# Optimization experiments

Measured on AMD Instinct MI355X. Metric: run time of the kernel, lower is better.

## Reference

```python
"""Hybrid decoder trunk: DEPTH layers of a Griffin-style parallel-branch hybrid block.

Each layer:
  h = RMSNorm(x)
  z = h @ W_in   (single combined projection; columns partitioned among all branches and the branch gates)
  branch A: chunked causal gMLP spatial gating (chunks of 128, 4 channel groups, lower-triangular 128x128 W_s)
  branch B: conv(4) -> RG-LRU (block-diagonal gates, a_t = sigmoid(L)^(8 r_t)) times GeLU gate branch
  branch C: sliding-window (128) GQA with QK-norm, partial rotary (first 16 of 64 dims, theta 5e5), per-head sinks
  branch D: 4-head cross-attention into 256 memory tokens (QK-norm, no rotary)
  each branch -> D_MODEL via its block of W_branch; merged as sum_b sigmoid(gate_b(h)) * p_b; then W_out; residual add
  x = x + W2 relu(W1 RMSNorm(x))^2   (squared-ReLU MLP, hidden 4*D_MODEL)

Inputs: x (BATCH, SEQ, D_MODEL), mem (BATCH, 256, D_MODEL), per-layer weights stacked on a leading DEPTH axis.
Output: (BATCH, SEQ, D_MODEL).
"""
import jax, jax.numpy as jnp
from jax import lax
import numpy as np

D_MODEL = 1024
BATCH = 2
SEQ = 8192
DEPTH = 4

N_MEM = 256
EPS = 1e-6
N_BRANCH = 4
BRANCH_W = D_MODEL // 2
GM_W = BRANCH_W
GM_GROUPS = 4
GM_CHUNK = 128
LRU_W = BRANCH_W
LRU_BLOCKS = 8
LRU_CONV = 4
LRU_C = 8.0
HEAD_DIM = 64
SWA_HEADS = BRANCH_W // HEAD_DIM
SWA_KV = 2
WINDOW = 128
ROPE_THETA = 500000.0
ROT_DIM = HEAD_DIM // 4
XA_HEADS = 4
XA_DIM = BRANCH_W // XA_HEADS
D_FF = 4 * D_MODEL

IN_SIZES = [2 * GM_W, 2 * LRU_W, SWA_HEADS * HEAD_DIM, SWA_KV * HEAD_DIM, SWA_KV * HEAD_DIM,
            XA_HEADS * XA_DIM, N_BRANCH * D_MODEL]
D_IN = sum(IN_SIZES)
IN_SPLITS = [int(v) for v in np.cumsum(IN_SIZES)[:-1]]


def rmsnorm(x, g):
    xf = x.astype(jnp.float32)
    y = xf * lax.rsqrt(jnp.mean(xf * xf, axis=-1, keepdims=True) + EPS)
    return (y * g.astype(jnp.float32)).astype(x.dtype)


def rope_tables(seq):
    pos = jnp.arange(seq, dtype=jnp.float32)
    inv = ROPE_THETA ** (-jnp.arange(0, ROT_DIM, 2, dtype=jnp.float32) / ROT_DIM)
    ang = pos[:, None] * inv[None, :]
    return jnp.cos(ang), jnp.sin(ang)


def partial_rope(x, cos, sin):
    xf = x.astype(jnp.float32)
    half = ROT_DIM // 2
    x1, x2, xp = xf[..., :half], xf[..., half:ROT_DIM], xf[..., ROT_DIM:]
    c = cos[None, :, None, :]
    s = sin[None, :, None, :]
    out = jnp.concatenate([x1 * c - x2 * s, x2 * c + x1 * s, xp], axis=-1)
    return out.astype(x.dtype)


def gmlp_branch(z, v_gain, ws, bs):
    B, S, _ = z.shape
    z = jax.nn.gelu(z)
    u, v = jnp.split(z, 2, axis=-1)
    v = rmsnorm(v, v_gain)
    nc = S // GM_CHUNK
    v = v.reshape(B, nc, GM_CHUNK, GM_GROUPS, GM_W // GM_GROUPS)
    causal = jnp.tril(jnp.ones((GM_CHUNK, GM_CHUNK), dtype=bool))
    w = jnp.where(causal[None], ws, jnp.zeros_like(ws))
    s = jnp.einsum('gts,bnsgc->bntgc', w, v) + bs.T[:, :, None]
    return u * s.reshape(B, S, GM_W)


def rglru_branch(z, conv_w, conv_b, wr, br, wi, bi, lam):
    B, S, _ = z.shape
    xb, gb = jnp.split(z, 2, axis=-1)
    xp = jnp.pad(xb, ((0, 0), (LRU_CONV - 1, 0), (0, 0)))
    xc = conv_b + xp[:, 0:S] * conv_w[0]
    for k in range(1, LRU_CONV):
        xc = xc + xp[:, k:k + S] * conv_w[k]
    xh = xc.reshape(B, S, LRU_BLOCKS, LRU_W // LRU_BLOCKS)
    r_gate = jax.nn.sigmoid(jnp.einsum('bshi,hij->bshj', xh, wr).reshape(B, S, LRU_W) + br)
    i_gate = jax.nn.sigmoid(jnp.einsum('bshi,hij->bshj', xh, wi).reshape(B, S, LRU_W) + bi)
    log_a = -LRU_C * r_gate.astype(jnp.float32) * jax.nn.softplus(-lam.astype(jnp.float32))
    a = jnp.exp(log_a)
    mult = jnp.sqrt(-jnp.expm1(2.0 * log_a))
    b_in = xc.astype(jnp.float32) * i_gate.astype(jnp.float32) * mult

    def combine(lhs, rhs):
        a1, b1 = lhs
        a2, b2 = rhs
        return a1 * a2, a2 * b1 + b2

    _, h = lax.associative_scan(combine, (a, b_in), axis=1)
    return jax.nn.gelu(gb) * h.astype(gb.dtype)


def swa_branch(q, k, v, q_gain, k_gain, sinks, cos, sin):
    B, S, _ = q.shape
    G = SWA_HEADS // SWA_KV
    nb = S // WINDOW
    q = partial_rope(rmsnorm(q.reshape(B, S, SWA_HEADS, HEAD_DIM), q_gain), cos, sin)
    k = partial_rope(rmsnorm(k.reshape(B, S, SWA_KV, HEAD_DIM), k_gain), cos, sin)
    v = v.reshape(B, S, SWA_KV, HEAD_DIM)
    qb = q.reshape(B, nb, WINDOW, SWA_KV, G, HEAD_DIM)
    kb = k.reshape(B, nb, WINDOW, SWA_KV, HEAD_DIM)
    vb = v.reshape(B, nb, WINDOW, SWA_KV, HEAD_DIM)
    pad = ((0, 0), (1, 0), (0, 0), (0, 0), (0, 0))
    kk = jnp.concatenate([jnp.pad(kb, pad)[:, :-1], kb], axis=2)
    vv = jnp.concatenate([jnp.pad(vb, pad)[:, :-1], vb], axis=2)
    scores = jnp.einsum('bnikgd,bnjkd->bnkgij', qb, kk).astype(jnp.float32) * (HEAD_DIM ** -0.5)
    qi = jnp.arange(WINDOW)[:, None]
    kj = jnp.arange(2 * WINDOW)[None, :]
    diff = qi + WINDOW - kj
    band = (diff >= 0) & (diff < WINDOW)
    first_ok = (jnp.arange(nb)[:, None, None] > 0) | (kj[None] >= WINDOW)
    valid = band[None] & first_ok
    scores = jnp.where(valid[None, :, None, None], scores, -jnp.inf)
    sink = sinks.astype(jnp.float32).reshape(SWA_KV, G)[None, None, :, :, None, None]
    m = jnp.maximum(jnp.max(scores, axis=-1, keepdims=True), sink)
    p = jnp.exp(scores - m)
    p = p / (jnp.sum(p, axis=-1, keepdims=True) + jnp.exp(sink - m))
    o = jnp.einsum('bnkgij,bnjkd->bnikgd', p.astype(vv.dtype), vv)
    return o.reshape(B, S, SWA_HEADS * HEAD_DIM)


def cross_branch(q, mem_n, w_kv, q_gain, k_gain):
    B, S, _ = q.shape
    M = mem_n.shape[1]
    q = rmsnorm(q.reshape(B, S, XA_HEADS, XA_DIM), q_gain)
    k, v = jnp.split(mem_n @ w_kv, 2, axis=-1)
    k = rmsnorm(k.reshape(B, M, XA_HEADS, XA_DIM), k_gain)
    v = v.reshape(B, M, XA_HEADS, XA_DIM)
    s = jnp.einsum('bshd,bmhd->bhsm', q, k).astype(jnp.float32) * (XA_DIM ** -0.5)
    p = jax.nn.softmax(s, axis=-1)
    o = jnp.einsum('bhsm,bmhd->bshd', p.astype(v.dtype), v)
    return o.reshape(B, S, XA_HEADS * XA_DIM)


def setup_inputs(seed: int = 0) -> dict:
    key = jax.random.key(seed)
    ks = jax.random.split(key, 32)
    f32 = jnp.float32
    nrm = lambda k, shape, scale: jax.random.normal(k, shape, f32) * scale
    gain = lambda k, shape: 1.0 + 0.01 * jax.random.normal(k, shape, f32)
    L = DEPTH
    a_c = jax.random.uniform(ks[12], (L, LRU_W), f32, 0.9, 0.999)
    a0 = a_c ** (1.0 / LRU_C)
    lam = jnp.log(a0) - jnp.log1p(-a0)
    return {
        "x": nrm(ks[0], (BATCH, SEQ, D_MODEL), 1.0),
        "mem": nrm(ks[1], (BATCH, N_MEM, D_MODEL), 1.0),
        "norm_mix": gain(ks[2], (L, D_MODEL)),
        "norm_mem": gain(ks[3], (L, D_MODEL)),
        "norm_mlp": gain(ks[4], (L, D_MODEL)),
        "w_in": nrm(ks[5], (L, D_MODEL, D_IN), D_MODEL ** -0.5),
        "b_gate": nrm(ks[6], (L, N_BRANCH, D_MODEL), 0.01),
        "gm_v_gain": gain(ks[7], (L, GM_W)),
        "gm_ws": nrm(ks[8], (L, GM_GROUPS, GM_CHUNK, GM_CHUNK), GM_CHUNK ** -0.5),
        "gm_bs": gain(ks[9], (L, GM_GROUPS, GM_CHUNK)),
        "lru_conv_w": nrm(ks[10], (L, LRU_CONV, LRU_W), LRU_CONV ** -0.5),
        "lru_conv_b": nrm(ks[11], (L, LRU_W), 0.01),
        "lru_wr": nrm(ks[13], (L, LRU_BLOCKS, LRU_W // LRU_BLOCKS, LRU_W // LRU_BLOCKS), (LRU_W // LRU_BLOCKS) ** -0.5),
        "lru_br": nrm(ks[14], (L, LRU_W), 0.01),
        "lru_wi": nrm(ks[15], (L, LRU_BLOCKS, LRU_W // LRU_BLOCKS, LRU_W // LRU_BLOCKS), (LRU_W // LRU_BLOCKS) ** -0.5),
        "lru_bi": nrm(ks[16], (L, LRU_W), 0.01),
        "lru_lambda": lam,
        "swa_q_gain": gain(ks[17], (L, HEAD_DIM)),
        "swa_k_gain": gain(ks[18], (L, HEAD_DIM)),
        "swa_sinks": nrm(ks[19], (L, SWA_HEADS), 0.5),
        "w_mem_kv": nrm(ks[20], (L, D_MODEL, 2 * XA_HEADS * XA_DIM), D_MODEL ** -0.5),
        "xa_q_gain": gain(ks[21], (L, XA_DIM)),
        "xa_k_gain": gain(ks[22], (L, XA_DIM)),
        "w_branch": nrm(ks[23], (L, N_BRANCH, BRANCH_W, D_MODEL), BRANCH_W ** -0.5),
        "w_out": nrm(ks[24], (L, D_MODEL, D_MODEL), D_MODEL ** -0.5),
        "w_ff1": nrm(ks[25], (L, D_MODEL, D_FF), D_MODEL ** -0.5),
        "w_ff2": nrm(ks[26], (L, D_FF, D_MODEL), D_FF ** -0.5),
    }


def reference(x, mem, norm_mix, norm_mem, norm_mlp, w_in, b_gate, gm_v_gain, gm_ws, gm_bs,
              lru_conv_w, lru_conv_b, lru_wr, lru_br, lru_wi, lru_bi, lru_lambda,
              swa_q_gain, swa_k_gain, swa_sinks, w_mem_kv, xa_q_gain, xa_k_gain,
              w_branch, w_out, w_ff1, w_ff2):
    B, S, D = x.shape
    cos, sin = rope_tables(S)
    for l in range(DEPTH):
        h = rmsnorm(x, norm_mix[l])
        z = h @ w_in[l]
        z_gm, z_lru, q_s, k_s, v_s, q_x, z_gate = jnp.split(z, IN_SPLITS, axis=-1)
        mem_n = rmsnorm(mem, norm_mem[l])
        o_gm = gmlp_branch(z_gm, gm_v_gain[l], gm_ws[l], gm_bs[l])
        o_lru = rglru_branch(z_lru, lru_conv_w[l], lru_conv_b[l], lru_wr[l], lru_br[l],
                             lru_wi[l], lru_bi[l], lru_lambda[l])
        o_swa = swa_branch(q_s, k_s, v_s, swa_q_gain[l], swa_k_gain[l], swa_sinks[l], cos, sin)
        o_xa = cross_branch(q_x, mem_n, w_mem_kv[l], xa_q_gain[l], xa_k_gain[l])
        o = jnp.stack([o_gm, o_lru, o_swa, o_xa], axis=2)
        p = jnp.einsum('bsnc,ncd->bsnd', o, w_branch[l])
        g = jax.nn.sigmoid(z_gate.reshape(B, S, N_BRANCH, D) + b_gate[l])
        x = x + jnp.sum(g * p, axis=2) @ w_out[l]
        h = rmsnorm(x, norm_mlp[l])
        x = x + jnp.square(jax.nn.relu(h @ w_ff1[l])) @ w_ff2[l]
    return x
```

## Files before the change

### kernel.hip

```cpp
#include <hip/hip_runtime.h>
#include <hip/hip_cooperative_groups.h>
#include <cstdio>
#include <cstdint>
namespace cg = cooperative_groups;

#define LAS __attribute__((address_space(3)))
#define GAS __attribute__((address_space(1)))
typedef unsigned short bf16_t;
typedef short bf16x8 __attribute__((ext_vector_type(8)));
typedef float f32x4 __attribute__((ext_vector_type(4)));
typedef unsigned u32x4 __attribute__((ext_vector_type(4)));
typedef unsigned u32x2 __attribute__((ext_vector_type(2)));

constexpr int M = 16384, D = 1024, DIN = 7424, NZA = 3328, NZG = 4096, FF = 4096, DEPTH = 4, NO = 2048;
constexpr float EPS = 1e-6f;
constexpr size_t MiB = 1u << 20;
constexpr size_t WS_CTL = 0, CTL_ZERO_BYTES = 64 * 1024;
constexpr size_t WS_WIN = 2 * MiB, WS_WBR = 17 * MiB, WS_WOUT = 21 * MiB, WS_WFF1 = 23 * MiB, WS_WFF2 = 31 * MiB, WS_WKV = 39 * MiB;
constexpr size_t WS_MEMN = 47 * MiB, WS_MEMKV = 48 * MiB, WS_SSQ = 52 * MiB, WS_CARRY = 53 * MiB, WS_XB = 54 * MiB;
constexpr size_t WS_ZA = 86 * MiB, WS_S = 86 * MiB, WS_MB = 150 * MiB, WS_ZG = 190 * MiB, WS_O = 318 * MiB, WS_LY = 382 * MiB, WS_LP = 414 * MiB, WS_MEMK = 446 * MiB, WS_MEMVT = 448 * MiB, WS_SPL = 450 * MiB, WS_END = 451 * MiB;
static_assert(WS_ZA + (size_t)M * NZA * 2 <= WS_ZG && WS_MB + (size_t)M * D * 2 <= WS_ZG && WS_WIN + (size_t)DIN * D * 2 <= WS_WBR, "ws map");

constexpr int LDS_BYTES = 147456, MISC_OFF = LDS_BYTES - 256;

__device__ __forceinline__ float bf2f(bf16_t h) { return __uint_as_float((unsigned)h << 16); }
__device__ __forceinline__ unsigned f2bf(float f) { unsigned u = __float_as_uint(f); return (u + 0x7fffu + ((u >> 16) & 1u)) >> 16; }
__device__ __forceinline__ unsigned pk2(float lo, float hi) { return f2bf(lo) | (f2bf(hi) << 16); }
__device__ __forceinline__ unsigned cvt_pk_bf16(float lo, float hi) { unsigned r; asm volatile("v_cvt_pk_bf16_f32 %0, %1, %2" : "=v"(r) : "v"(lo), "v"(hi)); return r; }
#define UNPACK8(VV, f, o) do { (f)[(o) + 0] = __uint_as_float((VV)[0] << 16); (f)[(o) + 1] = __uint_as_float((VV)[0] & 0xffff0000u); (f)[(o) + 2] = __uint_as_float((VV)[1] << 16); (f)[(o) + 3] = __uint_as_float((VV)[1] & 0xffff0000u); \
    (f)[(o) + 4] = __uint_as_float((VV)[2] << 16); (f)[(o) + 5] = __uint_as_float((VV)[2] & 0xffff0000u); (f)[(o) + 6] = __uint_as_float((VV)[3] << 16); (f)[(o) + 7] = __uint_as_float((VV)[3] & 0xffff0000u); } while (0)
#define PACK8(f, o) ((u32x4){pk2((f)[(o) + 0], (f)[(o) + 1]), pk2((f)[(o) + 2], (f)[(o) + 3]), pk2((f)[(o) + 4], (f)[(o) + 5]), pk2((f)[(o) + 6], (f)[(o) + 7])})
__device__ __forceinline__ float gelu_t(float x) { const float u = 0.7978845608028654f * (x + 0.044715f * x * x * x); return x * __builtin_amdgcn_rcpf(1.f + __expf(-2.f * u)); }
__device__ __forceinline__ float sigmoid_f(float x) { return __builtin_amdgcn_rcpf(1.f + __expf(-x)); }
__device__ __forceinline__ float row_rstd(const float* ssq, int row) {
    const f32x4* p = (const f32x4*)(ssq + (size_t)row * 16);
    const f32x4 a = p[0], b = p[1], c = p[2], d = p[3];
    const float s = (((a.x + a.y) + (a.z + a.w)) + ((b.x + b.y) + (b.z + b.w))) + (((c.x + c.y) + (c.z + c.w)) + ((d.x + d.y) + (d.z + d.w)));
    return rsqrtf(s * (1.f / 1024.f) + EPS);
}
#define LDS_WAIT() asm volatile("s_waitcnt lgkmcnt(0)" ::: "memory")
__device__ __forceinline__ int opaque_tid() { int t = threadIdx.x; asm volatile("" : "+v"(t)); return t; }

namespace pg8 {
constexpr int BM = 256, BK = 64, HALF = 128, HTB = HALF * BK * 2, STAGE_BYTES = 8 * HTB, NXCD = 8, WGM = 8;
__host__ __device__ __forceinline__ int lds_byte(int r, int c) { const int st = (r >> 4) * 2 + (c >> 5), rr = r & 15, cc = c & 31, ob = rr * 64 + cc * 2; return st * 1024 + (ob ^ (((ob >> 9) & 1) << 5)); }
__host__ __device__ __forceinline__ void stage_rc(int b, int& R, int& C) { const int st = b / 1024, sb = b % 1024, swz = sb ^ (((sb >> 9) & 1) << 5); R = (st >> 1) * 16 + swz / 64; C = (st & 1) * 32 + (swz % 64) / 2; }
__host__ __device__ __forceinline__ int perm32(int rho) { const int n = rho >> 4, i = rho & 15; return 8 * (i >> 2) + 4 * n + (i & 3); }

struct Unit { int pm, pn, b; };
struct Gemm { const bf16_t* A; const bf16_t* Bt; };

struct SchedStd {
    int nM, nN, nwg, G, c; size_t as, bs;
    __device__ void init(int M_, int N_, int G_, int c_, int lda, int ldb) { nM = M_ / BM; nN = N_ / BM; nwg = nM * nN; G = G_; c = c_; as = (size_t)BM * lda * 2; bs = (size_t)BM * ldb * 2; }
    __device__ bool tile(long L, Unit& u) const {
        if (L >= nwg) return false;
        int wgid = (int)L; { const int q = nwg / NXCD, r = nwg % NXCD, xcd = wgid % NXCD, off = wgid / NXCD; wgid = (xcd < r ? xcd * (q + 1) : r * (q + 1) + (xcd - r) * q) + off; }
        const int nig = WGM * nN, gid = wgid / nig, fm = gid * WGM, gsz = (nM - fm) < WGM ? (nM - fm) : WGM;
        u.pm = fm + ((wgid % nig) % gsz); u.pn = (wgid % nig) / gsz; u.b = 0; return true;
    }
    __device__ bool next(int i, Unit& u) const { return tile((long)i * G + c, u); }
    __device__ size_t aoff(const Unit& u) const { return (size_t)u.pm * as; }
    __device__ size_t boff(const Unit& u) const { return (size_t)u.pn * bs; }
};
struct SchedMerge {
    SchedStd t;
    __device__ bool next(int i, Unit& u) const { if (!t.tile((long)(i >> 2) * t.G + t.c, u)) return false; u.b = i & 3; return true; }
    __device__ size_t aoff(const Unit& u) const { return (size_t)u.pm * t.as + (size_t)u.b * 1024; }
    __device__ size_t boff(const Unit& u) const { return (size_t)u.pn * t.bs + (size_t)u.b * 1024; }
};
struct SchedKV {
    int c;
    __device__ bool next(int i, Unit& u) const { if (i > 0 || c >= 32) return false; u.b = c >> 3; u.pm = (c & 7) >> 2; u.pn = c & 3; return true; }
    __device__ size_t aoff(const Unit& u) const { return (size_t)u.pm * 256 * 1024 * 2; }
    __device__ size_t boff(const Unit& u) const { return ((size_t)u.b * 1024 + (size_t)u.pn * 256) * 1024 * 2; }
};

struct EpiZ {
    static constexpr bool PERM = true, KEEPS = false;
    bf16_t* za; bf16_t* zg; const float* ssq; const float* bgate;
    __device__ __forceinline__ void operator()(const f32x4 (&acc)[2][2][4][2], const Unit& u, int wr, int wc, int fr, int fq) const {
        const int row0 = u.pm * BM + wr * 64 + fr, pn = u.pn;
        bf16_t* base; int ldc, colt, mode;
        if (pn < 13) { base = za; ldc = NZA; colt = pn * 256; mode = (pn < 4 || pn == 6 || pn == 7) ? 1 : 0; }
        else { base = zg; ldc = NZG; colt = (pn - 13) * 256; mode = 2; }
        const int col0 = colt + wc * 32 + 8 * fq;
        f32x4 bv[2][2];
#pragma unroll
        for (int bj = 0; bj < 2; ++bj)
#pragma unroll
            for (int n = 0; n < 2; ++n) bv[bj][n] = (mode == 2) ? *(const f32x4*)(bgate + col0 + bj * HALF + 4 * n) : (f32x4){0.f, 0.f, 0.f, 0.f};
#pragma unroll
        for (int ai = 0; ai < 2; ++ai) {
            float rsm[4];
#pragma unroll
            for (int m = 0; m < 4; ++m) rsm[m] = row_rstd(ssq, row0 + ai * HALF + m * 16);
            asm volatile("" ::: "memory");
#pragma unroll
            for (int m = 0; m < 4; ++m) {
                const int row = row0 + ai * HALF + m * 16; const float rs = rsm[m];
                bf16_t* rowp = base + (size_t)row * ldc + col0;
#pragma unroll
                for (int bj = 0; bj < 2; ++bj) {
// ... 218 lines not shown
#undef PG8_SB
#undef PG8_STAGE
#undef PG8_LDA
#undef PG8_LDB
#undef PG8_MMA
#undef PG8_WAIT_V
#undef PG8_WAIT_L
#undef PG8_BAR
#undef PG8_SCHED
}
}

#define XB_TMO      128
#define XB_XCNT(j)  (256  + 64 * (j))
#define XB_XSUB(j)  (1280 + 64 * (j))
#define XB_XGEN(j)  (2304 + 64 * (j))
#define XB_TOP      3328
#define XB_TOPGEN   3392
#define XCD_BAR_WORDS 3456
#define XB_SPIN_CAP (1u << 23)
__device__ __forceinline__ unsigned xb_ld(unsigned* p)              { return __hip_atomic_load(p, __ATOMIC_RELAXED, __HIP_MEMORY_SCOPE_AGENT); }
__device__ __forceinline__ unsigned xb_add(unsigned* p, unsigned v) { return __hip_atomic_fetch_add(p, v, __ATOMIC_RELAXED, __HIP_MEMORY_SCOPE_AGENT); }
__device__ __forceinline__ unsigned xb_xcc_id() { return (unsigned)__builtin_amdgcn_s_getreg((3 << 11) | 20) & 0xFu; }
#define XB_SPIN(cond, bar) do { unsigned _sp = 0; while (cond) { __builtin_amdgcn_s_sleep(1); \
    if ((++_sp & 255u) == 0u) { if (xb_ld(&(bar)[XB_TMO])) break; if (_sp > XB_SPIN_CAP) { atomicAdd(&(bar)[XB_TMO], 1u); break; } } } } while (0)
struct XcdBarrier { unsigned* bar; unsigned x; volatile LAS unsigned* st; };
__device__ __forceinline__ XcdBarrier xcd_barrier_post(unsigned* bar, volatile LAS unsigned* st) {
    XcdBarrier b; b.bar = bar; b.x = xb_xcc_id(); b.st = st;
    if (threadIdx.x == 0) (void)xb_add(&bar[XB_XCNT(b.x)], 1u);
    return b;
}
__device__ __forceinline__ void xcd_barrier_complete(unsigned* bar, unsigned x, unsigned& nloc, unsigned& nx) {
    const unsigned G = gridDim.x * gridDim.y * gridDim.z;
    unsigned sum, cnt, mine, sp = 0u;
    for (;;) {
        sum = 0u; cnt = 0u; mine = 0u;
#pragma unroll
        for (unsigned j = 0; j < 16; ++j) { const unsigned c = xb_ld(&bar[XB_XCNT(j)]); sum += c; cnt += (c > 0u) ? 1u : 0u; mine = (j == x) ? c : mine; }
        if (sum == G) break;
        __builtin_amdgcn_s_sleep(1);
        if ((++sp & 255u) == 0u) { if (xb_ld(&bar[XB_TMO])) break; if (sp > XB_SPIN_CAP) { atomicAdd(&bar[XB_TMO], 1u); break; } }
    }
    nloc = mine > 0u ? mine : 1u; nx = cnt > 0u ? cnt : 1u;
}
__device__ __forceinline__ void xcd_barrier(const XcdBarrier& b) {
    asm volatile("s_waitcnt vmcnt(0)" ::: "memory");
    __syncthreads();
    if (threadIdx.x == 0) {
        unsigned* bar = b.bar;
        asm volatile("" : "+s"(bar));
        __builtin_amdgcn_s_waitcnt(0);
        unsigned nloc = b.st[0], nx = b.st[1];
        const unsigned bxcc = xb_xcc_id();
        if (nloc == 0u) { xcd_barrier_complete(bar, bxcc, nloc, nx); b.st[0] = nloc; b.st[1] = nx; }
        const unsigned old = xb_add(&bar[XB_XSUB(bxcc)], 1u);
        const unsigned gen = old / nloc;
        if (old + 1u == (gen + 1u) * nloc) {
            __builtin_amdgcn_fence(__ATOMIC_RELEASE, "agent");
            asm volatile("s_waitcnt vmcnt(0)" ::: "memory");
            const unsigned og = xb_add(&bar[XB_TOP], 1u);
            const unsigned tg = og / nx;
            if (og + 1u == (tg + 1u) * nx) xb_add(&bar[XB_TOPGEN], 1u);
            else XB_SPIN(xb_ld(&bar[XB_TOPGEN]) == tg, bar);
            __builtin_amdgcn_fence(__ATOMIC_ACQUIRE, "agent");
            xb_add(&bar[XB_XGEN(bxcc)], 1u);
            asm volatile("s_waitcnt vmcnt(0)" ::: "memory");
        } else {
            XB_SPIN(xb_ld(&bar[XB_XGEN(bxcc)]) == gen, bar);
            __builtin_amdgcn_fence(__ATOMIC_ACQUIRE, "agent");
            asm volatile("s_waitcnt vmcnt(0)" ::: "memory");
        }
    }
    __syncthreads();
}

struct Args { const float* in[27]; float* out; unsigned char* ws; };
enum { I_X = 0, I_MEM, I_NMIX, I_NMEM, I_NMLP, I_WIN, I_BGATE, I_GMVG, I_GMWS, I_GMBS, I_CONVW, I_CONVB, I_WR, I_BR, I_WI, I_BI, I_LAM, I_SQG, I_SKG, I_SINK, I_WKV, I_XQG, I_XKG, I_WBR, I_WOUT, I_WFF1, I_WFF2 };
struct Ctx {
    const float* const* in; float* x;
    bf16_t *wt_in, *wt_br, *wt_out, *wt_ff1, *wt_ff2, *wt_kv, *memn, *memkv, *xb, *za, *zg, *mb, *o;
    float *ssq, *carryA, *carryH, *S, *ly, *lp;
    bf16_t *memK, *memVt;
    float* spl;
};

__device__ __forceinline__ void transpose_item(const float* W, int N, bf16_t* WT, int ldk, int koff, const float* gain, LAS float* scr, int item, int lane) {
    const int nblk = N / 32, kb = item / nblk, nb = item % nblk, k0 = 64 * kb, n0 = 32 * nb;
#pragma unroll 8
    for (int i = 0; i < 32; ++i) { const int kk = 2 * i + (lane >> 5); float v = W[(size_t)(k0 + kk) * N + n0 + (lane & 31)]; if (gain) v *= gain[k0 + kk]; scr[kk * 33 + (lane & 31)] = v; }
    LDS_WAIT(); asm volatile("" ::: "memory");
    const int c = lane & 7;
#pragma unroll
    for (int j = 0; j < 4; ++j) { const int n = (lane >> 3) + 8 * j; const LAS float* s = scr + (8 * c) * 33 + n;
        u32x4 o; o.x = pk2(s[0 * 33], s[1 * 33]); o.y = pk2(s[2 * 33], s[3 * 33]); o.z = pk2(s[4 * 33], s[5 * 33]); o.w = pk2(s[6 * 33], s[7 * 33]);
        *(u32x4*)(WT + (size_t)(n0 + n) * ldk + koff + k0 + 8 * c) = o; }
    LDS_WAIT(); asm volatile("" ::: "memory");
}
__device__ __forceinline__ float wave_sum(float v) {
#pragma unroll
    for (int o = 1; o < 64; o <<= 1) v += __shfl_xor(v, o);
    return v;
}
__device__ __forceinline__ void conv_w(const Ctx& C, int which, int l, int item, LAS float* scr, int lane) {
    if (which == 0) transpose_item(C.in[I_WIN] + (size_t)l * D * DIN, DIN, C.wt_in, D, 0, C.in[I_NMIX] + l * D, scr, item, lane);
    else if (which == 1) { const int b = item >> 8; transpose_item(C.in[I_WBR] + (size_t)(l * 4 + b) * 512 * D, D, C.wt_br, 2048, b * 512, nullptr, scr, item & 255, lane); }
    else if (which == 2) transpose_item(C.in[I_WOUT] + (size_t)l * D * D, D, C.wt_out, D, 0, nullptr, scr, item, lane);
    else if (which == 3) transpose_item(C.in[I_WFF1] + (size_t)l * D * FF, FF, C.wt_ff1, D, 0, C.in[I_NMLP] + l * D, scr, item, lane);
    else if (which == 4) transpose_item(C.in[I_WFF2] + (size_t)l * FF * D, D, C.wt_ff2, FF, 0, nullptr, scr, item, lane);
    else transpose_item(C.in[I_WKV] + (size_t)l * D * D, D, C.wt_kv + (size_t)l * D * D, D, 0, C.in[I_NMEM] + l * D, scr, item, lane);
}
constexpr int IT_WIN = 16 * 232, IT_WBR = 1024, IT_WOUT = 512, IT_WFF1 = 2048, IT_WFF2 = 2048, IT_WKV = 512;

#ifndef REP_SWA
#define REP_SWA 1
#endif
#ifndef REP_XA
#define REP_XA 1
#endif
#ifndef REP_GM
#define REP_GM 1
#endif
#ifndef REP_LRU
#define REP_LRU 1
#endif
#ifndef REP_CONV
#define REP_CONV 1
#endif
#ifndef REP_FIX
#define REP_FIX 1
#endif
#ifndef REP_G1
#define REP_G1 1
#endif
#ifndef REP_G2
#define REP_G2 1
#endif
#ifndef REP_G4
#define REP_G4 1
#endif
#ifndef REP_G3
#define REP_G3 1
#endif
#ifndef REP_G5
#define REP_G5 1
#endif
#ifndef REP_MIX
#define REP_MIX 1
#endif
#ifndef REP_BAR
#define REP_BAR 1
#endif
#ifndef USE_MFMA_SWA
#define USE_MFMA_SWA 1
#endif
#ifndef USE_MFMA_XA
#define USE_MFMA_XA 1
#endif
#ifndef USE_MFMA_GM
#define USE_MFMA_GM 1
#endif
#ifndef USE_MFMA_LRU
#define USE_MFMA_LRU 1
#endif
#define ROPE_INV(i) ((i) == 0 ? 1.0f : (i) == 1 ? 0.19392274474868576f : (i) == 2 ? 0.03760603093086393f : (i) == 3 ? 0.007292664737217109f : (i) == 4 ? 0.001414213562373095f : (i) == 5 ? 0.0002742481756762073f : (i) == 6 ? 5.318295896944988e-05f : 1.031338537721246e-05f)
#define ROPE16(f, pos) do { _Pragma("unroll") for (int _i = 0; _i < 8; ++_i) { float _s, _c; sincosf((pos) * ROPE_INV(_i), &_s, &_c); const float _x1 = (f)[_i], _x2 = (f)[_i + 8]; (f)[_i] = _x1 * _c - _x2 * _s; (f)[_i + 8] = _x2 * _c + _x1 * _s; } } while (0)

// ... 485 lines not shown
        for (int cb = 0; cb < 8; ++cb) acc[cb] = (f32x4){0.f, 0.f, 0.f, 0.f};
        for (int ks = 0; ks < nks; ++ks) {
            const bf16x8 wf = *(const LAS bf16x8*)(Wl + (16 * w + fr) * 144 + 32 * ks + 8 * fq);
#pragma unroll
            for (int cb = 0; cb < 8; ++cb) { const bf16x8 vf = *(const LAS bf16x8*)(vT + (cb * 16 + fr) * 144 + 32 * ks + 8 * fq); acc[cb] = MFMA16(wf, vf, acc[cb]); }
        }
        const float* bs = C.in[I_GMBS] + (size_t)(l * 4 + g) * 128 + 16 * w + 4 * fq;
        const float* vg = C.in[I_GMVG] + l * 512 + g * 128;
#pragma unroll
        for (int cb = 0; cb < 8; ++cb) { const int c = cb * 16 + fr; const float gn = vg[c];
#pragma unroll
            for (int e = 0; e < 4; ++e) { const size_t r = (size_t)(row0 + 16 * w + 4 * fq + e);
                const float u = bf2f(C.za[r * NZA + g * 128 + c]);
                C.o[r * NO + g * 128 + c] = (bf16_t)f2bf(u * (gn * acc[cb][e] + bs[e])); } }
    }
    __syncthreads();
}

__device__ __forceinline__ void lru_item_mfma(LAS unsigned char* lds, const Ctx& C, int l, int tile, int hb) {
    const int tid = opaque_tid(), lane = tid & 63, w = __builtin_amdgcn_readfirstlane(tid >> 6), fr = lane & 15, fq = lane >> 4;
    LAS bf16_t* xcb = (LAS bf16_t*)lds;
    LAS bf16_t* wrT = xcb + 128 * 80;
    LAS bf16_t* wiT = wrT + 64 * 80;
    LAS float* xcf = (LAS float*)(lds + 40960);
    LAS float* aa = xcf + 8192;
    LAS float* bb = aa + 8192;
    LAS float* segA = bb + 8192;
    LAS float* segH = segA + 512;
    const int nb = tile & 63, row0 = tile * 128;
    {
        const int t = tid >> 2, c0 = (tid & 3) * 16, ch = hb * 64 + c0;
        float acc[16];
#pragma unroll
        for (int i = 0; i < 16; ++i) acc[i] = C.in[I_CONVB][l * 512 + ch + i];
#pragma unroll
        for (int k = 0; k < 4; ++k) {
            const int tt = t - 3 + k;
            if (nb * 128 + tt >= 0) {
                const u32x4* xp = (const u32x4*)(C.za + (size_t)(row0 + tt) * NZA + 1024 + ch);
                float f[16]; const u32x4 w0 = xp[0], w1 = xp[1]; UNPACK8(w0, f, 0); UNPACK8(w1, f, 8);
                const float* cw = C.in[I_CONVW] + (size_t)(l * 4 + k) * 512 + ch;
#pragma unroll
                for (int i = 0; i < 16; ++i) acc[i] += cw[i] * f[i];
            }
        }
#pragma unroll
        for (int i = 0; i < 4; ++i) *(LAS f32x4*)(xcf + t * 64 + c0 + 4 * i) = (f32x4){acc[4 * i], acc[4 * i + 1], acc[4 * i + 2], acc[4 * i + 3]};
        *(LAS u32x4*)(xcb + t * 80 + c0) = PACK8(acc, 0); *(LAS u32x4*)(xcb + t * 80 + c0 + 8) = PACK8(acc, 8);
        const int wi_ = tid >> 3, j0 = (tid & 7) * 8;
        const f32x4* wrp = (const f32x4*)(C.in[I_WR] + (size_t)(l * 8 + hb) * 4096 + wi_ * 64 + j0); const f32x4* wip = (const f32x4*)(C.in[I_WI] + (size_t)(l * 8 + hb) * 4096 + wi_ * 64 + j0);
        const f32x4 r0 = wrp[0], r1 = wrp[1], q0 = wip[0], q1 = wip[1];
#pragma unroll
        for (int e = 0; e < 4; ++e) { wrT[(j0 + e) * 80 + wi_] = (bf16_t)f2bf(r0[e]); wrT[(j0 + 4 + e) * 80 + wi_] = (bf16_t)f2bf(r1[e]); wiT[(j0 + e) * 80 + wi_] = (bf16_t)f2bf(q0[e]); wiT[(j0 + 4 + e) * 80 + wi_] = (bf16_t)f2bf(q1[e]); }
    }
    __syncthreads();
    {
        bf16x8 xf[2];
#pragma unroll
        for (int ks = 0; ks < 2; ++ks) xf[ks] = *(const LAS bf16x8*)(xcb + (16 * w + fr) * 80 + 32 * ks + 8 * fq);
#pragma unroll
        for (int jb = 0; jb < 4; ++jb) {
            f32x4 ar = (f32x4){0.f, 0.f, 0.f, 0.f}, ai = (f32x4){0.f, 0.f, 0.f, 0.f};
#pragma unroll
            for (int ks = 0; ks < 2; ++ks) { const bf16x8 wf = *(const LAS bf16x8*)(wrT + (jb * 16 + fr) * 80 + 32 * ks + 8 * fq); ar = MFMA16(xf[ks], wf, ar);
                const bf16x8 wf2 = *(const LAS bf16x8*)(wiT + (jb * 16 + fr) * 80 + 32 * ks + 8 * fq); ai = MFMA16(xf[ks], wf2, ai); }
            const int j = jb * 16 + fr, chj = l * 512 + hb * 64 + j;
            const float br = C.in[I_BR][chj], bi = C.in[I_BI][chj], sp8 = -8.f * C.spl[chj];
#pragma unroll
            for (int e = 0; e < 4; ++e) { const int t = 16 * w + 4 * fq + e;
                const float r = sigmoid_f(ar[e] + br), ig = sigmoid_f(ai[e] + bi);
                const float a = __expf(r * sp8); const float mult = __builtin_amdgcn_sqrtf(fmaxf(1.f - a * a, 0.f));
                aa[t * 64 + j] = a; bb[t * 64 + j] = xcf[t * 64 + j] * ig * mult; }
        }
    }
    __syncthreads();
    const int j = tid & 63, sg = tid >> 6;
    {
        float hh = 0.f, P = 1.f;
#pragma unroll 4
        for (int k = 0; k < 16; ++k) { const int t = sg * 16 + k; const float a = aa[t * 64 + j]; hh = a * hh + bb[t * 64 + j]; P *= a; aa[t * 64 + j] = P; bb[t * 64 + j] = hh; }
        segA[sg * 64 + j] = P; segH[sg * 64 + j] = hh;
    }
    __syncthreads();
    {
        float Hc = 0.f, Pc = 1.f;
        for (int s2 = 0; s2 < sg; ++s2) { const float a = segA[s2 * 64 + j]; Hc = a * Hc + segH[s2 * 64 + j]; Pc *= a; }
        const int chj = hb * 64 + j;
        float hl = 0.f, pl = 1.f;
#pragma unroll 4
        for (int k = 0; k < 16; ++k) { const int t = sg * 16 + k; hl = bb[t * 64 + j] + aa[t * 64 + j] * Hc; pl = aa[t * 64 + j] * Pc;
            const float G = bf2f(C.za[(size_t)(row0 + t) * NZA + 1536 + chj]);
            C.ly[(size_t)(row0 + t) * 512 + chj] = G * hl; C.lp[(size_t)(row0 + t) * 512 + chj] = G * pl; }
        if (sg == 7) { C.carryA[(size_t)tile * 512 + chj] = pl; C.carryH[(size_t)tile * 512 + chj] = hl; }
    }
    __syncthreads();
}

__device__ __forceinline__ void fix_item(const Ctx& C, int tile, int half) {
    const int c = opaque_tid(), b = tile >> 6, nb = tile & 63, row0 = tile * 128 + half * 64;
    float H = 0.f;
    for (int jn = 0; jn < nb; ++jn) { const size_t idx = (size_t)(b * 64 + jn) * 512 + c; H = C.carryA[idx] * H + C.carryH[idx]; }
    for (int t = 0; t < 64; ++t) { const size_t r = (size_t)(row0 + t); C.o[r * NO + 512 + c] = (bf16_t)f2bf(C.ly[r * 512 + c] + C.lp[r * 512 + c] * H); }
}

__global__ void __launch_bounds__(512, 2) fwd_megakernel(Args args) {
    extern __shared__ __attribute__((aligned(16))) unsigned char lds_raw[];
    LAS unsigned char* lds = (LAS unsigned char*)lds_raw;
    volatile LAS unsigned* MISC = (volatile LAS unsigned*)(lds + MISC_OFF);
    const int tid = threadIdx.x, lane = tid & 63, wave = __builtin_amdgcn_readfirstlane(tid >> 6);
    const int G = gridDim.x, bx = blockIdx.x;
    unsigned char* ws = args.ws;
    Ctx C;
    C.in = args.in; C.x = args.out;
    C.wt_in = (bf16_t*)(ws + WS_WIN); C.wt_br = (bf16_t*)(ws + WS_WBR); C.wt_out = (bf16_t*)(ws + WS_WOUT); C.wt_ff1 = (bf16_t*)(ws + WS_WFF1); C.wt_ff2 = (bf16_t*)(ws + WS_WFF2); C.wt_kv = (bf16_t*)(ws + WS_WKV);
    C.memn = (bf16_t*)(ws + WS_MEMN); C.memkv = (bf16_t*)(ws + WS_MEMKV); C.xb = (bf16_t*)(ws + WS_XB); C.za = (bf16_t*)(ws + WS_ZA); C.zg = (bf16_t*)(ws + WS_ZG); C.mb = (bf16_t*)(ws + WS_MB); C.o = (bf16_t*)(ws + WS_O);
    C.ssq = (float*)(ws + WS_SSQ); C.carryA = (float*)(ws + WS_CARRY); C.carryH = C.carryA + 128 * 512; C.S = (float*)(ws + WS_S); C.ly = (float*)(ws + WS_LY); C.lp = (float*)(ws + WS_LP); C.memK = (bf16_t*)(ws + WS_MEMK); C.memVt = (bf16_t*)(ws + WS_MEMVT); C.spl = (float*)(ws + WS_SPL);

    if (tid < 64) MISC[tid] = 0u;
    __syncthreads();
    XcdBarrier bar = xcd_barrier_post((unsigned*)(ws + WS_CTL), MISC + 8);
    const int gw = bx * 8 + wave, NGW = G * 8;
    LAS float* scr = (LAS float*)(lds + wave * 16384);

    for (int it = gw; it < IT_WIN + 4 * IT_WKV; it += NGW) {
        if (it < IT_WIN) conv_w(C, 0, 0, it, scr, lane);
        else { const int r = it - IT_WIN; conv_w(C, 5, r / IT_WKV, r % IT_WKV, scr, lane); }
    }
    for (int m = gw; m < M + 512; m += NGW) {
        if (m < M) {
            const f32x4* xr = (const f32x4*)(C.in[I_X] + (size_t)m * D) + lane; f32x4 v[4]; float s = 0.f;
#pragma unroll
            for (int jj = 0; jj < 4; ++jj) { v[jj] = xr[64 * jj]; s += (v[jj].x * v[jj].x + v[jj].y * v[jj].y) + (v[jj].z * v[jj].z + v[jj].w * v[jj].w); }
            s = wave_sum(s);
            f32x4* xo = (f32x4*)(C.x + (size_t)m * D) + lane; u32x2* bo = (u32x2*)(C.xb + (size_t)m * D) + lane;
#pragma unroll
            for (int jj = 0; jj < 4; ++jj) { xo[64 * jj] = v[jj]; bo[64 * jj] = (u32x2){pk2(v[jj].x, v[jj].y), pk2(v[jj].z, v[jj].w)}; }
            if (lane < 16) C.ssq[(size_t)m * 16 + lane] = (lane == 0) ? s : 0.f;
        } else {
            const int r = m - M;
            const f32x4* xr = (const f32x4*)(C.in[I_MEM] + (size_t)r * D) + lane; f32x4 v[4]; float s = 0.f;
#pragma unroll
            for (int jj = 0; jj < 4; ++jj) { v[jj] = xr[64 * jj]; s += (v[jj].x * v[jj].x + v[jj].y * v[jj].y) + (v[jj].z * v[jj].z + v[jj].w * v[jj].w); }
            s = wave_sum(s); const float rs = rsqrtf(s * (1.f / 1024.f) + EPS);
            u32x2* bo = (u32x2*)(C.memn + (size_t)r * D) + lane;
#pragma unroll
            for (int jj = 0; jj < 4; ++jj) bo[64 * jj] = (u32x2){pk2(v[jj].x * rs, v[jj].y * rs), pk2(v[jj].z * rs, v[jj].w * rs)};
        }
    }
    { const int gt = bx * 512 + tid; if (gt < DEPTH * 512) C.spl[gt] = log1pf(expf(-C.in[I_LAM][gt])); }
    __syncthreads();
    if (args.ws == nullptr) cg::this_grid().sync();
    xcd_barrier(bar);

    for (int l = 0; l < DEPTH; ++l) {
        if (l == 0 && bx >= 64 && bx < 96) {
            pg8::Gemm g{C.memn, C.wt_kv}; pg8::SchedKV S{bx - 64}; pg8::EpiKV E{C.memkv};
            pg8::gemm_phase<pg8::EpiKV, pg8::SchedKV, true, D, D, D>(lds, g, S, E);
        }
        {
#ifndef SKIP_G1
            pg8::Gemm g{C.xb, C.wt_in}; pg8::SchedStd S; S.init(M, DIN, G, bx, D, D);
            pg8::EpiZ E{C.za, C.zg, C.ssq, C.in[I_BGATE] + (size_t)l * 4 * D};
            for (int rep = 0; rep < REP_G1; ++rep) pg8::gemm_phase<pg8::EpiZ, pg8::SchedStd, true, D, D, D>(lds, g, S, E);
#endif

        }
        const int cfirst = (l == 0) ? 96 : 64;
        if (G == 256 && bx >= cfirst) {
            const int lane_c = opaque_tid() & 63;
            const int cw = (bx - cfirst) * 8 + wave, NCW = (G - cfirst) * 8;
            for (int it = cw; it < IT_WBR + IT_WOUT + IT_WFF1 + IT_WFF2; it += NCW) {
                int r = it;
                if (r < IT_WBR) { conv_w(C, 1, l, r, scr, lane_c); continue; } r -= IT_WBR;
                if (r < IT_WOUT) { conv_w(C, 2, l, r, scr, lane_c); continue; } r -= IT_WOUT;
                if (r < IT_WFF1) { conv_w(C, 3, l, r, scr, lane_c); continue; } r -= IT_WFF1;
                conv_w(C, 4, l, r, scr, lane_c);
            }
        }
        xcd_barrier(bar);
        {
            if (l == 0) { kvprep_phase(C, gw, NGW, opaque_tid() & 63); xcd_barrier(bar); }
            for (int rmix = 0; rmix < REP_MIX; ++rmix) {
#if USE_MFMA_SWA
            for (int rep = 0; rep < REP_SWA; ++rep) for (int it = bx; it < 256; it += G) swa_item_mfma(lds, C, l, it >> 1, it & 1);
#else
            for (int it = bx; it < 1024; it += G) swa_item(lds, C, l, it >> 3, it & 7);
#endif
#if USE_MFMA_XA
            for (int rep = 0; rep < REP_XA; ++rep) for (int it = bx; it < 256; it += G) xa_pair_mfma(lds, C, l, it);
#else
            for (int it = bx; it < 512; it += G) xa_item(lds, C, l, it >> 2, it & 3);
#endif
#if USE_MFMA_GM
            for (int rep = 0; rep < REP_GM; ++rep) for (int it = bx; it < 512; it += G) gm_item_mfma(lds, C, l, it >> 2, it & 3);
#else
            for (int it = bx; it < 512; it += G) gm_item(lds, C, l, it >> 2, it & 3);
#endif
#if USE_MFMA_LRU
            for (int rep = 0; rep < REP_LRU; ++rep) for (int it = bx; it < 1024; it += G) lru_item_mfma(lds, C, l, it >> 3, it & 7);
#else
            for (int it = bx; it < 1024; it += G) lru_item(lds, C, l, it >> 3, it & 7);
#endif
            }
            const int lane_c = opaque_tid() & 63;
            const int NC0 = (G == 256) ? 0 : IT_WBR + IT_WOUT + IT_WFF1 + IT_WFF2;
            const int NC = IT_WBR + IT_WOUT + IT_WFF1 + IT_WFF2 + (l + 1 < DEPTH ? IT_WIN : 0);
            for (int rep = 0; rep < REP_CONV; ++rep) for (int it = gw + (IT_WBR + IT_WOUT + IT_WFF1 + IT_WFF2 - NC0); it < NC; it += NGW) {
                int r = it;
                if (r < IT_WBR) { conv_w(C, 1, l, r, scr, lane_c); continue; } r -= IT_WBR;
                if (r < IT_WOUT) { conv_w(C, 2, l, r, scr, lane_c); continue; } r -= IT_WOUT;
                if (r < IT_WFF1) { conv_w(C, 3, l, r, scr, lane_c); continue; } r -= IT_WFF1;
                if (r < IT_WFF2) { conv_w(C, 4, l, r, scr, lane_c); continue; } r -= IT_WFF2;
                conv_w(C, 0, l + 1, r, scr, lane_c);
            }
            __syncthreads();
        }
        xcd_barrier(bar);
        for (int rep = 0; rep < REP_FIX; ++rep) for (int it = bx; it < 256; it += G) fix_item(C, it >> 1, it & 1);
        for (int rep = 0; rep < REP_BAR; ++rep) xcd_barrier(bar);
        {
#ifndef SKIP_G2
            pg8::Gemm g{C.o, C.wt_br}; pg8::SchedMerge S; S.t.init(M, D, G, bx, NO, NO);
            pg8::EpiMerge E{C.zg, C.mb};
            for (int rep = 0; rep < REP_G2; ++rep) pg8::gemm_phase<pg8::EpiMerge, pg8::SchedMerge, true, NO, NO, 512>(lds, g, S, E);
#endif

        }
        xcd_barrier(bar);
        {
#ifndef SKIP_G3
            pg8::Gemm g{C.mb, C.wt_out}; pg8::SchedStd S; S.init(M, D, G, bx, D, D);
            for (int rep = 1; rep < REP_G3; ++rep) { pg8::EpiRes E0{C.x, C.ly, C.o, C.S}; pg8::gemm_phase<pg8::EpiRes, pg8::SchedStd, true, D, D, D>(lds, g, S, E0); }
            pg8::EpiRes E{C.x, C.x, C.xb, C.ssq};
            pg8::gemm_phase<pg8::EpiRes, pg8::SchedStd, true, D, D, D>(lds, g, S, E);
#endif

        }
        xcd_barrier(bar);
        {
#ifndef SKIP_G4
            pg8::Gemm g{C.xb, C.wt_ff1}; pg8::SchedStd S; S.init(M, FF, G, bx, D, D);
            pg8::EpiFF1 E{C.zg, C.ssq};
            for (int rep = 0; rep < REP_G4; ++rep) pg8::gemm_phase<pg8::EpiFF1, pg8::SchedStd, true, D, D, D>(lds, g, S, E);
#endif

        }
        xcd_barrier(bar);
        {
#ifndef SKIP_G5
            pg8::Gemm g{C.zg, C.wt_ff2}; pg8::SchedStd S; S.init(M, D, G, bx, FF, FF);
            for (int rep = 1; rep < REP_G5; ++rep) { pg8::EpiRes E0{C.x, C.ly, C.o, C.S}; pg8::gemm_phase<pg8::EpiRes, pg8::SchedStd, true, FF, FF, FF>(lds, g, S, E0); }
            pg8::EpiRes E{C.x, C.x, C.xb, C.ssq};
            pg8::gemm_phase<pg8::EpiRes, pg8::SchedStd, true, FF, FF, FF>(lds, g, S, E);
#endif

        }
        if (l + 1 < DEPTH) xcd_barrier(bar);
    }
}

extern "C" void kernel_launch(void* const* d_in, const int* in_sizes, int n_in, void* d_out, int out_size, void* d_ws, size_t ws_size, hipStream_t stream) {
    static int grid = 0;
    if (grid == 0) {
        if (n_in != 27 || out_size != M * D || ws_size < WS_END) { fprintf(stderr, "kernel_launch: unexpected shapes: n_in %d out %d ws %zu (need %zu)\n", n_in, out_size, ws_size, (size_t)WS_END); grid = -1; return; }
        int dev = 0, cus = 0, per_cu = 0;
        hipGetDevice(&dev); hipDeviceGetAttribute(&cus, hipDeviceAttributeMultiprocessorCount, dev);
        if (hipFuncSetAttribute((const void*)fwd_megakernel, hipFuncAttributeMaxDynamicSharedMemorySize, LDS_BYTES) != hipSuccess) { fprintf(stderr, "kernel_launch: hipFuncSetAttribute failed\n"); grid = -1; return; }
        if (hipOccupancyMaxActiveBlocksPerMultiprocessor(&per_cu, (const void*)fwd_megakernel, 512, LDS_BYTES) != hipSuccess || per_cu < 1) { fprintf(stderr, "kernel_launch: occupancy query says %d\n", per_cu); per_cu = 1; }
        (void)hipGetLastError();
        grid = cus;
        if (grid != 256) fprintf(stderr, "kernel_launch: note: %d CUs\n", grid);
    }
    if (grid < 0) return;
    hipMemsetAsync((char*)d_ws + WS_CTL, 0, CTL_ZERO_BYTES, stream);
    Args a{};
    for (int i = 0; i < 27; ++i) a.in[i] = (const float*)d_in[i];
    a.out = (float*)d_out; a.ws = (unsigned char*)d_ws;
    void* kargs[] = {&a};
    hipError_t e = hipLaunchCooperativeKernel((const void*)fwd_megakernel, dim3(grid), dim3(512), kargs, LDS_BYTES, stream);
    if (e != hipSuccess) fprintf(stderr, "kernel_launch: cooperative launch failed: %s\n", hipGetErrorString(e));
}
```

Baseline: 3.965 ms.

## Replace LRU carry fix-up pass with decoupled look-back chained scan

The RG-LRU chunk scan now publishes per-tile aggregates and inclusive prefixes as flagged 64-bit words in global memory. Each tile looks back over up to 16 predecessors to get its incoming state, then writes the final gated output straight into the branch output buffer. This removes the separate fix_item pass, one grid-wide barrier, and the ly/lp intermediate round trip. In exchange it adds spin-waiting between blocks and a reordered tile schedule, which risks stalls or deadlock if predecessors are not resident, guarded only by a spin cap.

```diff
diff --git a/kernel.hip b/kernel.hip
--- a/kernel.hip
+++ b/kernel.hip
@@ -18,7 +18,7 @@
 constexpr size_t WS_CTL = 0, CTL_ZERO_BYTES = 64 * 1024;
 constexpr size_t WS_WIN = 2 * MiB, WS_WBR = 17 * MiB, WS_WOUT = 21 * MiB, WS_WFF1 = 23 * MiB, WS_WFF2 = 31 * MiB, WS_WKV = 39 * MiB;
 constexpr size_t WS_MEMN = 47 * MiB, WS_MEMKV = 48 * MiB, WS_SSQ = 52 * MiB, WS_CARRY = 53 * MiB, WS_XB = 54 * MiB;
-constexpr size_t WS_ZA = 86 * MiB, WS_S = 86 * MiB, WS_MB = 150 * MiB, WS_ZG = 190 * MiB, WS_O = 318 * MiB, WS_LY = 382 * MiB, WS_LP = 414 * MiB, WS_MEMK = 446 * MiB, WS_MEMVT = 448 * MiB, WS_SPL = 450 * MiB, WS_END = 451 * MiB;
+constexpr size_t WS_ZA = 86 * MiB, WS_S = 86 * MiB, WS_MB = 150 * MiB, WS_ZG = 190 * MiB, WS_O = 318 * MiB, WS_LY = 382 * MiB, WS_LP = 414 * MiB, WS_MEMK = 446 * MiB, WS_MEMVT = 448 * MiB, WS_SPL = 450 * MiB, WS_AGG = 451 * MiB, WS_INC = 453 * MiB, WS_END = 455 * MiB;
 static_assert(WS_ZA + (size_t)M * NZA * 2 <= WS_ZG && WS_MB + (size_t)M * D * 2 <= WS_ZG && WS_WIN + (size_t)DIN * D * 2 <= WS_WBR, "ws map");
 
 constexpr int LDS_BYTES = 147456, MISC_OFF = LDS_BYTES - 256;
@@ -403,6 +403,7 @@
     float *ssq, *carryA, *carryH, *S, *ly, *lp;
     bf16_t *memK, *memVt;
     float* spl;
+    unsigned long long *agg, *inc;
 };
 
 __device__ __forceinline__ void transpose_item(const float* W, int N, bf16_t* WT, int ldk, int koff, const float* gain, LAS float* scr, int item, int lane) {
@@ -1054,16 +1055,44 @@
         segA[sg * 64 + j] = P; segH[sg * 64 + j] = hh;
     }
     __syncthreads();
-    {
-        float Hc = 0.f, Pc = 1.f;
-        for (int s2 = 0; s2 < sg; ++s2) { const float a = segA[s2 * 64 + j]; Hc = a * Hc + segH[s2 * 64 + j]; Pc *= a; }
-        const int chj = hb * 64 + j;
-        float hl = 0.f, pl = 1.f;
+    LAS float* cin = segH + 512;
+    float Hc = 0.f, Pc = 1.f;
+    for (int s2 = 0; s2 < sg; ++s2) { const float a = segA[s2 * 64 + j]; Hc = a * Hc + segH[s2 * 64 + j]; Pc *= a; }
+    const int chj = hb * 64 + j, bt = tile >> 6;
+    const size_t wbase = (size_t)l * 128 * 512 + chj;
+    if (sg == 7) {
+        const float At = Pc * segA[7 * 64 + j], Hl = segA[7 * 64 + j] * Hc + segH[7 * 64 + j];
+        __hip_atomic_store(C.agg + wbase + (size_t)tile * 512, ((unsigned long long)__float_as_uint(Hl) << 32) | (unsigned long long)(__float_as_uint(At) | 1u), __ATOMIC_RELAXED, __HIP_MEMORY_SCOPE_AGENT);
+    }
+    if (sg == 0) {
+        const int r0 = nb & ~15;
+        unsigned long long wv[16]; unsigned spins = 0;
+        for (;;) {
+            bool ok = true;
+#pragma unroll
+            for (int i = 0; i < 16; ++i) {
+                const int n = r0 - 1 + i; const bool need = (i == 0) ? (r0 > 0) : (n < nb);
+                const unsigned long long* pw = (i == 0 ? C.inc : C.agg) + wbase + (size_t)(bt * 64 + (need ? n : 0)) * 512;
+                wv[i] = need ? __hip_atomic_load(pw, __ATOMIC_RELAXED, __HIP_MEMORY_SCOPE_AGENT) : 1ull;
+                ok = ok && (wv[i] != 0ull);
+            }
+            if (ok || ++spins > (1u << 20)) break;
+            __builtin_amdgcn_s_sleep(2);
+        }
+        float Hin = (r0 > 0) ? __uint_as_float((unsigned)(wv[0] >> 32)) : 0.f;
+#pragma unroll
+        for (int i = 1; i < 16; ++i) if (r0 - 1 + i < nb) Hin = __uint_as_float((unsigned)wv[i]) * Hin + __uint_as_float((unsigned)(wv[i] >> 32));
+        cin[j] = Hin;
+    }
+    __syncthreads();
+    {
+        const float Hs = Hc + Pc * cin[j];
+        float hl = 0.f;
 #pragma unroll 4
-        for (int k = 0; k < 16; ++k) { const int t = sg * 16 + k; hl = bb[t * 64 + j] + aa[t * 64 + j] * Hc; pl = aa[t * 64 + j] * Pc;
+        for (int k = 0; k < 16; ++k) { const int t = sg * 16 + k; hl = bb[t * 64 + j] + aa[t * 64 + j] * Hs;
             const float G = bf2f(C.za[(size_t)(row0 + t) * NZA + 1536 + chj]);
-            C.ly[(size_t)(row0 + t) * 512 + chj] = G * hl; C.lp[(size_t)(row0 + t) * 512 + chj] = G * pl; }
-        if (sg == 7) { C.carryA[(size_t)tile * 512 + chj] = pl; C.carryH[(size_t)tile * 512 + chj] = hl; }
+            C.o[(size_t)(row0 + t) * NO + 512 + chj] = (bf16_t)f2bf(G * hl); }
+        if (sg == 7) __hip_atomic_store(C.inc + wbase + (size_t)tile * 512, ((unsigned long long)__float_as_uint(hl) << 32) | 1ull, __ATOMIC_RELAXED, __HIP_MEMORY_SCOPE_AGENT);
     }
     __syncthreads();
 }
@@ -1086,7 +1115,7 @@
     C.in = args.in; C.x = args.out;
     C.wt_in = (bf16_t*)(ws + WS_WIN); C.wt_br = (bf16_t*)(ws + WS_WBR); C.wt_out = (bf16_t*)(ws + WS_WOUT); C.wt_ff1 = (bf16_t*)(ws + WS_WFF1); C.wt_ff2 = (bf16_t*)(ws + WS_WFF2); C.wt_kv = (bf16_t*)(ws + WS_WKV);
     C.memn = (bf16_t*)(ws + WS_MEMN); C.memkv = (bf16_t*)(ws + WS_MEMKV); C.xb = (bf16_t*)(ws + WS_XB); C.za = (bf16_t*)(ws + WS_ZA); C.zg = (bf16_t*)(ws + WS_ZG); C.mb = (bf16_t*)(ws + WS_MB); C.o = (bf16_t*)(ws + WS_O);
-    C.ssq = (float*)(ws + WS_SSQ); C.carryA = (float*)(ws + WS_CARRY); C.carryH = C.carryA + 128 * 512; C.S = (float*)(ws + WS_S); C.ly = (float*)(ws + WS_LY); C.lp = (float*)(ws + WS_LP); C.memK = (bf16_t*)(ws + WS_MEMK); C.memVt = (bf16_t*)(ws + WS_MEMVT); C.spl = (float*)(ws + WS_SPL);
+    C.ssq = (float*)(ws + WS_SSQ); C.carryA = (float*)(ws + WS_CARRY); C.carryH = C.carryA + 128 * 512; C.S = (float*)(ws + WS_S); C.ly = (float*)(ws + WS_LY); C.lp = (float*)(ws + WS_LP); C.memK = (bf16_t*)(ws + WS_MEMK); C.memVt = (bf16_t*)(ws + WS_MEMVT); C.spl = (float*)(ws + WS_SPL); C.agg = (unsigned long long*)(ws + WS_AGG); C.inc = (unsigned long long*)(ws + WS_INC);
 
     if (tid < 64) MISC[tid] = 0u;
     __syncthreads();
@@ -1120,6 +1149,7 @@
         }
     }
     { const int gt = bx * 512 + tid; if (gt < DEPTH * 512) C.spl[gt] = log1pf(expf(-C.in[I_LAM][gt])); }
+    { u32x4* zp = (u32x4*)(ws + WS_AGG); for (int i = bx * 512 + tid; i < (int)((WS_END - WS_AGG) / 16); i += G * 512) zp[i] = (u32x4){0u, 0u, 0u, 0u}; }
     __syncthreads();
     if (args.ws == nullptr) cg::this_grid().sync();
     xcd_barrier(bar);
@@ -1169,7 +1199,7 @@
             for (int it = bx; it < 512; it += G) gm_item(lds, C, l, it >> 2, it & 3);
 #endif
 #if USE_MFMA_LRU
-            for (int rep = 0; rep < REP_LRU; ++rep) for (int it = bx; it < 1024; it += G) lru_item_mfma(lds, C, l, it >> 3, it & 7);
+            for (int it = bx; it < 1024; it += G) lru_item_mfma(lds, C, l, ((it >> 3) & 1) * 64 + (it >> 4), it & 7);
 #else
             for (int it = bx; it < 1024; it += G) lru_item(lds, C, l, it >> 3, it & 7);
 #endif
@@ -1188,8 +1218,6 @@
             __syncthreads();
         }
         xcd_barrier(bar);
-        for (int rep = 0; rep < REP_FIX; ++rep) for (int it = bx; it < 256; it += G) fix_item(C, it >> 1, it & 1);
-        for (int rep = 0; rep < REP_BAR; ++rep) xcd_barrier(bar);
         {
 #ifndef SKIP_G2
             pg8::Gemm g{C.o, C.wt_br}; pg8::SchedMerge S; S.t.init(M, D, G, bx, NO, NO);
```

New measurement: 3.872 ms. -2.3%, faster.
